# Performance work log

Hardware: AMD Instinct MI355X
Metric: run time of the kernel (lower is better)

The kernel has to match this reference:

```python
import jax, jax.numpy as jnp
from jax import lax
import numpy as np

D_MODEL = 2048
BATCH = 1
SEQ = 8192
DEPTH = 4
DEC_BATCH = 8
DEC_SEQ = 64
PAST_LEN = 1024

CHUNK = 64
Q_BLOCK = 128
N_MIXERS = 3
HEAD_DIM = 128
ATTN_HEADS = 12
ATTN_W = ATTN_HEADS * HEAD_DIM
N_MEM = 256
MEM_HEADS = 4
MEM_W = MEM_HEADS * HEAD_DIM
GLA_HEADS = 4
GLA_DK = 192
GLA_DV = 384
GLA_KW = GLA_HEADS * GLA_DK
GLA_VW = GLA_HEADS * GLA_DV
GLA_RANK = 16
GLA_GATE_TEMP = 16.0
D_FF = 4 * D_MODEL
RMS_EPS = 1e-6
FOX_COLS = (ATTN_W, ATTN_W, ATTN_W, ATTN_HEADS, MEM_W)
SB_COLS = (ATTN_W, ATTN_W, ATTN_W, MEM_W)
GLA_COLS = (GLA_KW, GLA_KW, GLA_VW, GLA_VW, GLA_RANK, MEM_W)
N_FOX = len(range(0, DEPTH, N_MIXERS))
N_SB = len(range(1, DEPTH, N_MIXERS))
N_GLA = len(range(2, DEPTH, N_MIXERS))


def rmsnorm(x, g):
    xf = x.astype(jnp.float32)
    y = xf * lax.rsqrt(jnp.mean(jnp.square(xf), axis=-1, keepdims=True) + RMS_EPS)
    return (y * g.astype(jnp.float32)).astype(x.dtype)


def split_cols(z, sizes):
    return jnp.split(z, [int(c) for c in np.cumsum(sizes)[:-1]], axis=-1)


def heads(a, n, d):
    return a.reshape(a.shape[0], a.shape[1], n, d)


def query_blocks(a, nb):
    return jnp.swapaxes(a.reshape(a.shape[0], nb, Q_BLOCK, *a.shape[2:]), 0, 1)


def unblock(a):
    return jnp.swapaxes(a, 0, 1).reshape(a.shape[1], -1, *a.shape[3:])


def fox_attend(q, k, v, fq, fk, q_pos, k_pos):
    s = jnp.einsum('bqhd,bkhd->bhqk', q, k, preferred_element_type=jnp.float32) * (HEAD_DIM ** -0.5)
    bias = jnp.swapaxes(fq, 1, 2)[:, :, :, None] - jnp.swapaxes(fk, 1, 2)[:, :, None, :]
    s = jnp.where(k_pos[None, :] <= q_pos[:, None], s + bias, -jnp.inf)
    p = jax.nn.softmax(s, axis=-1)
    return jnp.einsum('bhqk,bkhd->bqhd', p.astype(v.dtype), v)


def sb_attend(q, k, v, q_pos, k_pos):
    z = jnp.einsum('bqhd,bkhd->bhqk', q, k, preferred_element_type=jnp.float32) * (HEAD_DIM ** -0.5)
    mask = k_pos[None, :] < q_pos[:, None]
    sp = jnp.where(mask, jax.nn.softplus(z), 0.0)
    after = lax.cumsum(sp, axis=3, reverse=True) - sp
    a = jnp.where(mask, jnp.exp(jax.nn.log_sigmoid(z) - after), 0.0)
    return jnp.einsum('bhqk,bkhd->bqhd', a.astype(v.dtype), v)


def fox_mixer(h, w_in, b_f, past):
    B, T, _ = h.shape
    q, k, v, f_logit, q_mem = split_cols(h @ w_in, FOX_COLS)
    q, k, v = (heads(a, ATTN_HEADS, HEAD_DIM) for a in (q, k, v))
    logf = jax.nn.log_sigmoid((f_logit + b_f).astype(jnp.float32))
    if past is None:
        F = jnp.cumsum(logf, axis=1)
        pos = jnp.arange(T)
        nb = T // Q_BLOCK

        def block(args):
            qb, fb, pb = args
            return fox_attend(qb, k, v, fb, F, pb, pos)

        o = unblock(lax.map(block, (query_blocks(q, nb), query_blocks(F, nb), pos.reshape(nb, Q_BLOCK))))
    else:
        pk, pv, plogf = past
        P = pk.shape[1]
        F = jnp.cumsum(jnp.concatenate([plogf.astype(jnp.float32), logf], axis=1), axis=1)
        o = fox_attend(q, jnp.concatenate([pk, k], axis=1), jnp.concatenate([pv, v], axis=1),
                       F[:, P:], F, P + jnp.arange(T), jnp.arange(P + T))
    return o.reshape(B, T, ATTN_W), q_mem, (k, v, logf.astype(h.dtype))


def sb_mixer(h, w_in, past):
    B, T, _ = h.shape
    q, k, v, q_mem = split_cols(h @ w_in, SB_COLS)
    q, k, v = (heads(a, ATTN_HEADS, HEAD_DIM) for a in (q, k, v))
    if past is None:
        pos = jnp.arange(T)
        nb = T // Q_BLOCK

        def block(args):
            qb, pb = args
            return sb_attend(qb, k, v, pb, pos)

        o = unblock(lax.map(block, (query_blocks(q, nb), pos.reshape(nb, Q_BLOCK))))
    else:
        pk, pv = past
        P = pk.shape[1]
        o = sb_attend(q, jnp.concatenate([pk, k], axis=1), jnp.concatenate([pv, v], axis=1),
                      P + jnp.arange(T), jnp.arange(P + T))
    return o.reshape(B, T, ATTN_W), q_mem, (k, v)


def gla_recurrence(q, k, v, log_a, S0):
    B, T, H, dk = q.shape
    C = min(CHUNK, T)
    n = T // C
    causal = jnp.tril(jnp.ones((C, C), dtype=bool))[None, :, :, None, None]

    def chunks(a):
        return jnp.swapaxes(a.astype(jnp.float32).reshape(B, n, C, *a.shape[2:]), 0, 1)

    def step(S, xs):
        qc, kc, vc, gc = xs
        G = jnp.cumsum(gc, axis=1)
        o_inter = jnp.einsum('bthk,bhkv->bthv', qc * jnp.exp(G), S)
        decay = jnp.exp(jnp.where(causal, G[:, :, None] - G[:, None, :], -jnp.inf))
        A = jnp.einsum('bthk,bshk,btshk->bhts', qc, kc, decay)
        o_intra = jnp.einsum('bhts,bshv->bthv', A, vc)
        G_last = G[:, -1]
        S_new = jnp.exp(G_last)[..., None] * S + jnp.einsum(
            'bshk,bshv->bhkv', kc * jnp.exp(G_last[:, None] - G), vc)
        return S_new, o_inter + o_intra

    S, o = lax.scan(step, S0.astype(jnp.float32), (chunks(q), chunks(k), chunks(v), chunks(log_a)))
    return unblock(o), S.astype(S0.dtype)


def gla_mixer(h, w_in, w_gate2, b_gate, b_r, norm_g, S0):
    B, T, _ = h.shape
    q, k, v, r, g_low, q_mem = split_cols(h @ w_in, GLA_COLS)
    log_a = jax.nn.log_sigmoid((g_low @ w_gate2 + b_gate).astype(jnp.float32)) / GLA_GATE_TEMP
    o, S = gla_recurrence(heads(q, GLA_HEADS, GLA_DK) * (GLA_DK ** -0.5), heads(k, GLA_HEADS, GLA_DK),
                          heads(v, GLA_HEADS, GLA_DV), heads(log_a, GLA_HEADS, GLA_DK), S0)
    o = rmsnorm(o.astype(h.dtype), norm_g).reshape(B, T, GLA_VW) * jax.nn.silu(r + b_r)
    return o, q_mem, S


def memory_kv(mem, g, w_kv):
    B, M, _ = mem.shape
    mk, mv = jnp.split(rmsnorm(mem, g) @ w_kv, 2, axis=-1)
    return mk.reshape(B, M, MEM_HEADS, HEAD_DIM), mv.reshape(B, M, MEM_HEADS, HEAD_DIM)


def memory_attend(q_mem, mk, mv):
    B, T, _ = q_mem.shape
    q = heads(q_mem, MEM_HEADS, HEAD_DIM)
    s = jnp.einsum('bqhd,bmhd->bhqm', q, mk, preferred_element_type=jnp.float32) * (HEAD_DIM ** -0.5)
    p = jax.nn.softmax(s, axis=-1)
    return jnp.einsum('bhqm,bmhd->bqhd', p.astype(mv.dtype), mv).reshape(B, T, MEM_W)


def squared_relu_mlp(h, w_up, w_down):
    return jnp.square(jax.nn.relu(h @ w_up)) @ w_down


def setup_inputs(seed: int = 0) -> dict:
    key = jax.random.key(seed)
    ks = jax.random.split(key, 32)
    D = D_MODEL

    def nrm(i, shape, scale):
        return jax.random.normal(ks[i], shape, jnp.float32) * scale

    return {
        'x_prompt': nrm(0, (BATCH, SEQ, D), 1.0),
        'x_sample': nrm(1, (DEC_BATCH, DEC_SEQ, D), 1.0),
        'cache_fox_k': nrm(2, (N_FOX, DEC_BATCH, PAST_LEN, ATTN_HEADS, HEAD_DIM), 1.0),
        'cache_fox_v': nrm(3, (N_FOX, DEC_BATCH, PAST_LEN, ATTN_HEADS, HEAD_DIM), 1.0),
        'cache_fox_logf': jax.nn.log_sigmoid(2.0 + nrm(4, (N_FOX, DEC_BATCH, PAST_LEN, ATTN_HEADS), 1.0)),
        'cache_sb_k': nrm(5, (N_SB, DEC_BATCH, PAST_LEN, ATTN_HEADS, HEAD_DIM), 1.0),
        'cache_sb_v': nrm(6, (N_SB, DEC_BATCH, PAST_LEN, ATTN_HEADS, HEAD_DIM), 1.0),
        'state_gla': nrm(7, (N_GLA, DEC_BATCH, GLA_HEADS, GLA_DK, GLA_DV), 0.5),
        'cache_mem_k': nrm(8, (DEPTH, DEC_BATCH, N_MEM, MEM_HEADS, HEAD_DIM), 1.0),
        'cache_mem_v': nrm(9, (DEPTH, DEC_BATCH, N_MEM, MEM_HEADS, HEAD_DIM), 1.0),
        'mem_prompt': nrm(10, (BATCH, N_MEM, D), 1.0),
        'norm_mix_g': 1.0 + nrm(11, (DEPTH, D), 0.02),
        'norm_mlp_g': 1.0 + nrm(12, (DEPTH, D), 0.02),
        'norm_mem_g': 1.0 + nrm(13, (DEPTH, D), 0.02),
        'norm_final_g': 1.0 + nrm(14, (D,), 0.02),
        'w_mem_kv': nrm(15, (DEPTH, D, 2 * MEM_W), D ** -0.5),
        'w_in_fox': nrm(16, (N_FOX, D, sum(FOX_COLS)), D ** -0.5),
        'b_forget': jax.random.uniform(ks[17], (N_FOX, ATTN_HEADS), jnp.float32, 0.0, 4.0),
        'w_out_fox': nrm(18, (N_FOX, ATTN_W + MEM_W, D), (ATTN_W + MEM_W) ** -0.5),
        'w_in_sb': nrm(19, (N_SB, D, sum(SB_COLS)), D ** -0.5),
        'w_out_sb': nrm(20, (N_SB, ATTN_W + MEM_W, D), (ATTN_W + MEM_W) ** -0.5),
        'w_in_gla': nrm(21, (N_GLA, D, sum(GLA_COLS)), D ** -0.5),
        'w_gate2_gla': nrm(22, (N_GLA, GLA_RANK, GLA_KW), GLA_RANK ** -0.5),
        'b_gate_gla': nrm(23, (N_GLA, GLA_KW), 0.1),
        'b_outgate_gla': nrm(24, (N_GLA, GLA_VW), 0.02),
        'norm_gla_g': 1.0 + nrm(25, (N_GLA, GLA_HEADS, GLA_DV), 0.02),
        'w_out_gla': nrm(26, (N_GLA, GLA_VW + MEM_W, D), (GLA_VW + MEM_W) ** -0.5),
        'w_up': nrm(27, (DEPTH, D, D_FF), D ** -0.5),
        'w_down': nrm(28, (DEPTH, D_FF, D), D_FF ** -0.5),
    }


def reference(x_prompt, x_sample, cache_fox_k, cache_fox_v, cache_fox_logf, cache_sb_k, cache_sb_v,
              state_gla, cache_mem_k, cache_mem_v, mem_prompt, norm_mix_g, norm_mlp_g, norm_mem_g,
              norm_final_g, w_mem_kv, w_in_fox, b_forget, w_out_fox, w_in_sb, w_out_sb, w_in_gla,
              w_gate2_gla, b_gate_gla, b_outgate_gla, norm_gla_g, w_out_gla, w_up, w_down):

    def trunk(x, sample):
        fox_st, sb_st, gla_st, mem_st = [], [], [], []
        for i in range(DEPTH):
            kind, j = i % N_MIXERS, i // N_MIXERS
            h = rmsnorm(x, norm_mix_g[i])
            if sample:
                mk, mv = cache_mem_k[i], cache_mem_v[i]
            else:
                mk, mv = memory_kv(mem_prompt, norm_mem_g[i], w_mem_kv[i])
                mem_st.append((mk, mv))
            if kind == 0:
                past = (cache_fox_k[j], cache_fox_v[j], cache_fox_logf[j]) if sample else None
                o, q_mem, st = fox_mixer(h, w_in_fox[j], b_forget[j], past)
                fox_st.append(st)
                w_out = w_out_fox[j]
            elif kind == 1:
                past = (cache_sb_k[j], cache_sb_v[j]) if sample else None
                o, q_mem, st = sb_mixer(h, w_in_sb[j], past)
                sb_st.append(st)
                w_out = w_out_sb[j]
            else:
                S0 = state_gla[j] if sample else jnp.zeros((x.shape[0], GLA_HEADS, GLA_DK, GLA_DV), x.dtype)
                o, q_mem, st = gla_mixer(h, w_in_gla[j], w_gate2_gla[j], b_gate_gla[j], b_outgate_gla[j],
                                         norm_gla_g[j], S0)
                gla_st.append(st)
                w_out = w_out_gla[j]
            x = x + jnp.concatenate([o, memory_attend(q_mem, mk, mv)], axis=-1) @ w_out
            x = x + squared_relu_mlp(rmsnorm(x, norm_mlp_g[i]), w_up[i], w_down[i])
        return rmsnorm(x, norm_final_g), fox_st, sb_st, gla_st, mem_st

    y_prompt, fox_p, sb_p, gla_p, mem_p = trunk(x_prompt, False)
    y_sample, fox_s, sb_s, gla_s, _ = trunk(x_sample, True)

    def stack(sts, n):
        return jnp.stack([st[n] for st in sts])

    return (y_prompt, y_sample,
            stack(fox_p, 0), stack(fox_p, 1), stack(fox_p, 2),
            stack(sb_p, 0), stack(sb_p, 1), jnp.stack(gla_p),
            stack(mem_p, 0), stack(mem_p, 1),
            stack(fox_s, 0), stack(fox_s, 1), stack(fox_s, 2),
            stack(sb_s, 0), stack(sb_s, 1), jnp.stack(gla_s))
```

## Files before the change

kernel.hip:

```cpp
#include <hip/hip_runtime.h>
#include <hip/hip_bf16.h>
#include <cstdio>
#include <cstdint>

#define MK_PER_PHASE 0
#ifndef MK_PER_PHASE
#define MK_PER_PHASE 0
#endif

constexpr int DM = 2048, TP = 8192, TS = 512, MT = TP + TS, NB = 8, CSEQ = 64, PAST = 1024, SKS = PAST + CSEQ;
constexpr int HD = 128, NH = 12, AW = NH * HD, MEMW = 512, NMEM = 256, MH = 4;
constexpr int GH = 4, GDK = 192, GDV = 384, GKW = GH * GDK, GVW = GH * GDV, GRANK = 16;
constexpr int DFF = 8192, ZLD = 5376, NLAYER = 4;
constexpr int NCHUNK = TP / 64 + NB;
constexpr float RMS_EPS = 1e-6f;

constexpr size_t O_YP = 0;
constexpr size_t O_YS = O_YP + (size_t)TP * DM;
constexpr size_t O_FKP = O_YS + (size_t)TS * DM;
constexpr size_t O_FVP = O_FKP + (size_t)2 * TP * AW;
constexpr size_t O_FLP = O_FVP + (size_t)2 * TP * AW;
constexpr size_t O_SKP = O_FLP + (size_t)2 * TP * NH;
constexpr size_t O_SVP = O_SKP + (size_t)TP * AW;
constexpr size_t O_GSP = O_SVP + (size_t)TP * AW;
// ... 152 lines not shown
#pragma unroll
        for (int m = 0; m < 4; ++m) { const f32x4* p = (const f32x4*)(rss + (size_t)(row0 + ai * HALF + m * 16) * 32 + fq * 8); a[ai][m] = p[0]; b[ai][m] = p[1]; }
#pragma unroll
    for (int ai = 0; ai < 2; ++ai)
#pragma unroll
        for (int m = 0; m < 4; ++m) { const f32x4 v = a[ai][m] + b[ai][m]; float s = (v[0] + v[1]) + (v[2] + v[3]); s += __shfl_xor(s, 16); s += __shfl_xor(s, 32); rs[ai][m] = rsqrtf(s * (1.0f / DM) + RMS_EPS); }
}
struct EpiIn {
    static constexpr bool PERM = true, AFTER_DRAIN = false;
    bf16_t* z; const float* rss; float* out; bf16_t* kvb; bf16_t* mkvb; const float* bfg; int kind, j;
    __device__ __forceinline__ void operator()(const f32x4 (&acc)[2][2][4][2], const Unit& u, int wr, int wc, int fr, int fq) const {
        const int row0 = u.pm * BM + wr * 64 + fr, colt = u.pn * BM, col0 = colt + wc * 32 + 8 * fq;
        if (u.g != 0) {
            const int e = u.g - 1; const bool isv = colt >= MEMW; float* of = out + (isv ? O_MVP : O_MKP) + (size_t)e * NMEM * MEMW; bf16_t* ob = mkvb + (size_t)e * NMEM * 1024;
#pragma unroll
            for (int ai = 0; ai < 2; ++ai)
#pragma unroll
                for (int m = 0; m < 4; ++m) { const int row = row0 + ai * HALF + m * 16;
#pragma unroll
                    for (int bj = 0; bj < 2; ++bj) { const int c = col0 + bj * HALF; const f32x4 v0 = acc[ai][bj][m][0], v1 = acc[ai][bj][m][1];
                        *(u32x4*)(ob + (size_t)row * 1024 + c) = pack8u(v0, v1);
                        float* o = of + (size_t)row * MEMW + (c - (isv ? MEMW : 0)); *(f32x4*)o = v0; *(f32x4*)(o + 4) = v1; } }
            return;
        }
        float rs[2][4]; row_rstd8(rss, row0, fq, rs);
        const bool kt = kind != 2 && colt >= AW && colt < 2 * AW, vt = kind != 2 && colt >= 2 * AW && colt < 3 * AW, smp = u.pm >= TP / BM;
        const int cbase = kt ? AW : 2 * AW;
        const size_t ocache = kind == 0 ? (smp ? (kt ? O_FKS : O_FVS) + (size_t)j * TS * AW : (kt ? O_FKP : O_FVP) + (size_t)j * TP * AW) : (smp ? (kt ? O_SKS : O_SVS) : (kt ? O_SKP : O_SVP));
        float* oc = out + ocache; bf16_t* kvs = kvb + (kt ? 0 : KVS_ONE / 2);
        const bool lft = kind == 0 && colt == 5120 && wc == 0 && fq < 2;
        float* lfo = out + (smp ? O_FLS + (size_t)j * TS * NH : O_FLP + (size_t)j * TP * NH);
#pragma unroll
        for (int ai = 0; ai < 2; ++ai)
#pragma unroll
            for (int m = 0; m < 4; ++m) { const int row = row0 + ai * HALF + m * 16, rr = smp ? row - TP : row; const float sc = rs[ai][m];
#pragma unroll
                for (int bj = 0; bj < 2; ++bj) { const int c = col0 + bj * HALF; const f32x4 v0 = acc[ai][bj][m][0] * sc, v1 = acc[ai][bj][m][1] * sc; const u32x4 w = pack8u(v0, v1);
                    *(u32x4*)(z + (size_t)row * ZLD + c) = w;
                    if (kt || vt) { const int cc = c - cbase; float* o = oc + (size_t)rr * AW + cc; *(f32x4*)o = v0; *(f32x4*)(o + 4) = v1;
                        if (smp) *(u32x4*)(kvs + ((size_t)(rr >> 6) * SKS + PAST + (rr & 63)) * AW + cc) = w; }
                    if (lft && bj == 0) {
                        float* o = lfo + (size_t)rr * NH;
#pragma unroll
                        for (int e = 0; e < 8; ++e) { const int h = 8 * fq + e; if (h < NH) o[h] = log_sigmoidf((e < 4 ? v0[e & 3] : v1[e & 3]) + bfg[h]); } } } }
    }
};
struct EpiRes {
    static constexpr bool PERM = true, AFTER_DRAIN = false;
    float* x; bf16_t* xb; float* rss;
    __device__ __forceinline__ void operator()(const f32x4 (&acc)[2][2][4][2], const Unit& u, int wr, int wc, int fr, int fq) const {
        const int row0 = u.pm * BM + wr * 64 + fr, col0 = u.pn * BM + wc * 32 + 8 * fq;
#pragma unroll
        for (int ai = 0; ai < 2; ++ai)
#pragma unroll
            for (int m = 0; m < 4; ++m) { const int row = row0 + ai * HALF + m * 16; float ss = 0.f;
#pragma unroll
                for (int bj = 0; bj < 2; ++bj) { float* p = x + (size_t)row * DM + col0 + bj * HALF;
                    const f32x4 a = *(const f32x4*)p + acc[ai][bj][m][0], b = *(const f32x4*)(p + 4) + acc[ai][bj][m][1];
                    *(f32x4*)p = a; *(f32x4*)(p + 4) = b; *(u32x4*)(xb + (size_t)row * DM + col0 + bj * HALF) = pack8u(a, b);
                    ss += (a[0] * a[0] + a[1] * a[1]) + (a[2] * a[2] + a[3] * a[3]) + (b[0] * b[0] + b[1] * b[1]) + (b[2] * b[2] + b[3] * b[3]); }
                ss += __shfl_xor(ss, 16); ss += __shfl_xor(ss, 32);
                if (fq == 0) rss[(size_t)row * 32 + u.pn * 4 + wc] = ss;
                if (m & 1) asm volatile("" ::: "memory"); }
    }
};
struct EpiUp {
    static constexpr bool PERM = true, AFTER_DRAIN = false;
    bf16_t* o; const float* rss;
    __device__ __forceinline__ void operator()(const f32x4 (&acc)[2][2][4][2], const Unit& u, int wr, int wc, int fr, int fq) const {
        const int row0 = u.pm * BM + wr * 64 + fr, col0 = u.pn * BM + wc * 32 + 8 * fq;
        float rs[2][4]; row_rstd8(rss, row0, fq, rs);
#pragma unroll
        for (int ai = 0; ai < 2; ++ai)
#pragma unroll
            for (int m = 0; m < 4; ++m) { const int row = row0 + ai * HALF + m * 16; const float sc = rs[ai][m];
#pragma unroll
                for (int bj = 0; bj < 2; ++bj) { f32x4 v0 = acc[ai][bj][m][0] * sc, v1 = acc[ai][bj][m][1] * sc;
#pragma unroll
                    for (int e = 0; e < 4; ++e) { const float a = fmaxf(v0[e], 0.f), b = fmaxf(v1[e], 0.f); v0[e] = a * a; v1[e] = b * b; }
                    *(u32x4*)(o + (size_t)row * DFF + col0 + bj * HALF) = pack8u(v0, v1); } }
    }
};

template <class Epi>
__device__ __forceinline__ void gemm_phase(LAS unsigned char* lds, const int K, const int lda, const int ldb, const Sched& S, const Epi& E, const int tid) {
    const int wid = __builtin_amdgcn_readfirstlane(tid >> 6), lane = tid & 63, wr = wid >> 2, wc = wid & 3, fr = lane & 15, fq = lane >> 4;
    const int nt = K / BK;
    unsigned voffA[2], voffB[2];
#pragma unroll
    for (int i = 0; i < 2; ++i) { int R, C; stage_rc(tid * 16 + i * 8192, R, C); const int Rb = Epi::PERM ? ((R & ~31) + perm32(R & 31)) : R;
        voffA[i] = (unsigned)(R * lda + C) * 2u; voffB[i] = (unsigned)(Rb * ldb + C) * 2u; }
    const size_t kstep = (size_t)(BK * 2);
    const size_t hstepA = (size_t)HALF * lda * 2, hstepB = (size_t)HALF * ldb * 2;
    const unsigned ldsw = (unsigned)wid * 1024u;
    const int aoff = lds_byte(wr * 64 + fr, fq * 8), boff = lds_byte(wc * 32 + fr, fq * 8);
#define PG8_SA(b, h) (((b) * 2 + (h)) * HTB)
#define PG8_SB(b, h) ((4 + (b) * 2 + (h)) * HTB)
#define PG8_STAGE(bufoff, gbase, voff) do { _Pragma("unroll") for (int _i = 0; _i < 2; ++_i) \
        __builtin_amdgcn_global_load_lds((const unsigned*)((const char*)(gbase) + (voff)[_i]), (LAS unsigned*)(lds + (bufoff) + ldsw + _i * 8192), 16, 0, 0); } while (0)
#define PG8_LDA(dst, b, h) do { _Pragma("unroll") for (int m = 0; m < 4; ++m) _Pragma("unroll") for (int k = 0; k < 2; ++k) dst[m][k] = *(const LAS bf16x8*)(lds + PG8_SA(b, h) + aoff + m * 2048 + k * 1024); } while (0)
#define PG8_LDB(dst, b, h) do { _Pragma("unroll") for (int n = 0; n < 2; ++n) _Pragma("unroll") for (int k = 0; k < 2; ++k) dst[n][k] = *(const LAS bf16x8*)(lds + PG8_SB(b, h) + boff + n * 2048 + k * 1024); } while (0)
#define PG8_MMA(ai, bj, At, Bt) do { __builtin_amdgcn_s_setprio(1); _Pragma("unroll") for (int m = 0; m < 4; ++m) _Pragma("unroll") for (int n = 0; n < 2; ++n) _Pragma("unroll") for (int k = 0; k < 2; ++k) \
        acc[ai][bj][m][n] = __builtin_amdgcn_mfma_f32_16x16x32_bf16(Bt[n][k], At[m][k], acc[ai][bj][m][n], 0, 0, 0); __builtin_amdgcn_s_setprio(0); } while (0)
#define PG8_WAIT_V(n) asm volatile("s_waitcnt vmcnt(" #n ")" ::: "memory")
#define PG8_WAIT_L(n) asm volatile("s_waitcnt lgkmcnt(" #n ")" ::: "memory")
#define PG8_BAR __builtin_amdgcn_s_barrier()
#define PG8_SCHED __builtin_amdgcn_sched_barrier(0)
    Unit cur, nxt; int ui = 0;
    if (!S.next(0, cur)) return;
    f32x4 acc[2][2][4][2];
#pragma unroll
    for (int a = 0; a < 2; ++a)
#pragma unroll
        for (int b = 0; b < 2; ++b)
#pragma unroll
            for (int m = 0; m < 4; ++m)
#pragma unroll
                for (int n = 0; n < 2; ++n) acc[a][b][m][n] = (f32x4){0.f, 0.f, 0.f, 0.f};
    bf16x8 At[4][2], B0[2][2], B1[2][2];
    const char* cA = cur.A; const char* cB = cur.B;
    PG8_STAGE(PG8_SB(0, 0), cB, voffB); PG8_STAGE(PG8_SB(0, 1), cB + hstepB, voffB); PG8_STAGE(PG8_SA(0, 0), cA, voffA); PG8_STAGE(PG8_SA(0, 1), cA + hstepA, voffA);
    if (wr == 1) PG8_BAR;
    PG8_WAIT_V(2); PG8_BAR;
    PG8_STAGE(PG8_SB(1, 0), cB + kstep, voffB); PG8_STAGE(PG8_SA(1, 0), cA + kstep, voffA); PG8_STAGE(PG8_SB(1, 1), cB + hstepB + kstep, voffB);
    PG8_WAIT_V(6); PG8_BAR;
    for (;;) {
        const bool has_next = S.next(ui + 1, nxt);
        const char* nA = has_next ? nxt.A : cA; const char* nB = has_next ? nxt.B : cB;
        for (int t = 0; t < nt; t += 2) {
            const bool last = (t == nt - 2);
            const char* a1 = cA + (size_t)(t + 1) * kstep;
            const char* a2 = last ? nA : cA + (size_t)(t + 2) * kstep; const char* b2 = last ? nB : cB + (size_t)(t + 2) * kstep;
            const char* a3 = a2 + kstep; const char* b3 = b2 + kstep;
            PG8_LDB(B0, 0, 0); PG8_LDB(B1, 0, 1); PG8_SCHED; PG8_LDA(At, 0, 0); PG8_STAGE(PG8_SA(1, 1), a1 + hstepA, voffA);
            PG8_WAIT_V(8); PG8_WAIT_L(0); PG8_BAR; PG8_MMA(0, 0, At, B0); PG8_MMA(0, 1, At, B1); PG8_BAR; PG8_SCHED;
            PG8_LDA(At, 0, 1); PG8_STAGE(PG8_SB(0, 0), b2, voffB); PG8_STAGE(PG8_SB(0, 1), b2 + hstepB, voffB); PG8_STAGE(PG8_SA(0, 0), a2, voffA);
            PG8_WAIT_V(8); PG8_WAIT_L(0); PG8_BAR; PG8_MMA(1, 0, At, B0); PG8_MMA(1, 1, At, B1); PG8_BAR; PG8_SCHED;
            PG8_LDB(B0, 1, 0); PG8_LDB(B1, 1, 1); PG8_SCHED; PG8_LDA(At, 1, 0); PG8_STAGE(PG8_SA(0, 1), a2 + hstepA, voffA);
            PG8_WAIT_V(8); PG8_WAIT_L(0); PG8_BAR; PG8_MMA(0, 0, At, B0); PG8_MMA(0, 1, At, B1); PG8_BAR; PG8_SCHED;
            PG8_LDA(At, 1, 1); PG8_STAGE(PG8_SB(1, 0), b3, voffB); PG8_STAGE(PG8_SB(1, 1), b3 + hstepB, voffB); PG8_STAGE(PG8_SA(1, 0), a3, voffA);
            PG8_WAIT_V(8); PG8_WAIT_L(0); PG8_BAR; PG8_MMA(1, 0, At, B0); PG8_MMA(1, 1, At, B1); PG8_BAR; PG8_SCHED;
        }
        if (wr == 0) PG8_BAR;
        E(acc, cur, wr, wc, fr, fq);
        if (!has_next) break;
#pragma unroll
        for (int a = 0; a < 2; ++a)
#pragma unroll
            for (int b = 0; b < 2; ++b)
#pragma unroll
                for (int m = 0; m < 4; ++m)
#pragma unroll
                    for (int n = 0; n < 2; ++n) acc[a][b][m][n] = (f32x4){0.f, 0.f, 0.f, 0.f};
        cur = nxt; cA = nA; cB = nB; ++ui;
        if (wr == 1) PG8_BAR;
    }
    PG8_WAIT_V(0);
    PG8_BAR;
#undef PG8_SA
#undef PG8_SB
#undef PG8_STAGE
#undef PG8_LDA
#undef PG8_LDB
#undef PG8_MMA
#undef PG8_WAIT_V
#undef PG8_WAIT_L
#undef PG8_BAR
#undef PG8_SCHED
// ... 418 lines not shown
#pragma unroll
        for (int r = 0; r < 16; ++r) { const int t = mt * 32 + att::crow(r, hi), s = nt * 32 + l32; const float v = (s <= t) ? a[r] : 0.f; Ab[t * KP + s] = (bf16_t)(cvtpk(v, 0.f) & 0xffffu); }
    }
    __syncthreads();
    const int mt = wid & 1, nt = wid >> 1;
    f32x16 oacc[3];
    const float* Sb = UT + (size_t)(c * GH + h) * GDV * GDK;
#pragma unroll
    for (int vs = 0; vs < 3; ++vs) {
        for (int it = tid; it < 128 * 24; it += 512) { const int v = it / 24, kb = (it % 24) * 8; const float* p = Sb + (size_t)(vs * 128 + v) * GDK + kb;
            *(u32x4*)(ST + v * QP + kb) = pack8u(*(const f32x4*)p, *(const f32x4*)(p + 4)); }
        for (int it = tid; it < 64 * 16; it += 512) { const int s = it & 63, vb = it >> 6; const u32x4 w = *(const u32x4*)(z + (size_t)(row0 + s) * ZLD + ZV + h * GDV + vs * 128 + vb * 8);
#pragma unroll
            for (int i = 0; i < 4; ++i) { VT[(vb * 8 + 2 * i) * KP + s] = (bf16_t)(w[i] & 0xffffu); VT[(vb * 8 + 2 * i + 1) * KP + s] = (bf16_t)(w[i] >> 16); } }
        __syncthreads();
        f32x16 a = f32x16{};
#pragma unroll
        for (int ks = 0; ks < 12; ++ks) { const bf16x8 x = *(const bf16x8*)(Qp + (mt * 32 + l32) * QP + ks * 16 + hi * 8), y = *(const bf16x8*)(ST + (nt * 32 + l32) * QP + ks * 16 + hi * 8);
            a = __builtin_amdgcn_mfma_f32_32x32x16_bf16(x, y, a, 0, 0, 0); }
#pragma unroll
        for (int ks = 0; ks < 4; ++ks) { const bf16x8 x = *(const bf16x8*)(Ab + (mt * 32 + l32) * KP + ks * 16 + hi * 8), y = *(const bf16x8*)(VT + (nt * 32 + l32) * KP + ks * 16 + hi * 8);
            a = __builtin_amdgcn_mfma_f32_32x32x16_bf16(x, y, a, 0, 0, 0); }
        oacc[vs] = a;
        __syncthreads();
    }
#pragma unroll
    for (int r = 0; r < 16; ++r) { float q = oacc[0][r] * oacc[0][r] + oacc[1][r] * oacc[1][r] + oacc[2][r] * oacc[2][r];
        q += __shfl_xor(q, 1); q += __shfl_xor(q, 2); q += __shfl_xor(q, 4); q += __shfl_xor(q, 8); q += __shfl_xor(q, 16);
        if (l32 == 0) RS[(mt * 32 + att::crow(r, hi)) * 4 + nt] = q; }
    __syncthreads();
#pragma unroll
    for (int r = 0; r < 16; ++r) { const int t = mt * 32 + att::crow(r, hi); const f32x4 q4 = *(const f32x4*)(RS + t * 4);
        const float rstd = rsqrtf(((q4[0] + q4[1]) + (q4[2] + q4[3])) * (1.0f / GDV) + RMS_EPS);
#pragma unroll
        for (int vs = 0; vs < 3; ++vs) { const int cv = h * GDV + vs * 128 + nt * 32 + l32;
            const float gate = bf2f(z[(size_t)(row0 + t) * ZLD + ZR + cv]) + br[cv]; const float sg = gate / (1.f + __expf(-gate));
            const float val = oacc[vs][r] * rstd * ng[cv] * sg; const float vn = __shfl_xor(val, 1);
            if ((l32 & 1) == 0) *(unsigned*)(oc + (size_t)(row0 + t) * DM + cv) = cvtpk(val, vn); } }
    __syncthreads();
}
}

__device__ __forceinline__ int in_rowmap(int kind, int c) {
    if (kind == 0) return c < 4608 ? c : (c < 4620 ? 5120 + (c - 4608) : 4608 + (c - 4620));
    if (kind == 2) return c < 4608 ? c : (c < 4624 ? 5120 + (c - 4608) : 4608 + (c - 4624));
    return c;
}
__device__ __forceinline__ void tr_item(const float* W, int K, int N, bf16_t* WT, int kind, const float* gain, float* scr, int item, int lane) {
    const int nblk = (N + 31) >> 5, kb = item / nblk, nb = item - kb * nblk, k0 = 64 * kb, n0 = 32 * nb;
    const int nn = n0 + (lane & 31); const bool ok = nn < N;
    const float* src = W + (size_t)(k0 + (lane >> 5)) * N + (ok ? nn : 0);
    float v[32];
#pragma unroll
    for (int i = 0; i < 32; ++i) v[i] = src[(size_t)(2 * i) * N];
    if (gain) {
#pragma unroll
        for (int i = 0; i < 32; ++i) v[i] *= gain[k0 + 2 * i + (lane >> 5)];
    }
#pragma unroll
    for (int i = 0; i < 32; ++i) scr[(2 * i + (lane >> 5)) * 33 + (lane & 31)] = ok ? v[i] : 0.f;
    LDS_WAIT(); asm volatile("" ::: "memory");
    const int c = lane & 7;
#pragma unroll
    for (int j = 0; j < 4; ++j) { const int n = (lane >> 3) + 8 * j; const float* s = scr + (8 * c) * 33 + n;
        if (n0 + n < N) { u32x4 o; o[0] = cvtpk(s[0 * 33], s[1 * 33]); o[1] = cvtpk(s[2 * 33], s[3 * 33]); o[2] = cvtpk(s[4 * 33], s[5 * 33]); o[3] = cvtpk(s[6 * 33], s[7 * 33]);
            *(u32x4*)(WT + (size_t)in_rowmap(kind, n0 + n) * K + k0 + 8 * c) = o; } }
    LDS_WAIT(); asm volatile("" ::: "memory");
}
template <int NF4>
__device__ __forceinline__ void cvt_row2(const float* s0, bf16_t* d0, const float* s1, bf16_t* d1, int lane) {
    f32x4 a[NF4], b[NF4];
#pragma unroll
    for (int q = 0; q < NF4; ++q) { a[q] = *(const f32x4*)(s0 + q * 256 + lane * 4); b[q] = *(const f32x4*)(s1 + q * 256 + lane * 4); }
#pragma unroll
    for (int q = 0; q < NF4; ++q) { u32x2 w = {cvtpk(a[q][0], a[q][1]), cvtpk(a[q][2], a[q][3])}; *(u32x2*)(d0 + q * 256 + lane * 4) = w;
        u32x2 x = {cvtpk(b[q][0], b[q][1]), cvtpk(b[q][2], b[q][3])}; *(u32x2*)(d1 + q * 256 + lane * 4) = x; }
}

#ifndef EN_MASK
#define EN_MASK 0xFFFF
#endif
#define EN(k) ((EN_MASK >> (k)) & 1)
struct Args { const float* in[29]; float* out; unsigned char* ws; int ph_lo, ph_hi; };
constexpr int PH_FINAL = 1 + 7 * NLAYER, PH_END = PH_FINAL + 1;
constexpr int PT_OFF = MISC_OFF + 256;
__device__ __forceinline__ unsigned long long ptab_raw(const char* lds, int k) {
    const unsigned long long v = ((const unsigned long long*)(lds + PT_OFF))[k];
    const unsigned l = __builtin_amdgcn_readfirstlane((unsigned)v), h = __builtin_amdgcn_readfirstlane((unsigned)(v >> 32));
    return ((unsigned long long)h << 32) | l;
}
#define PIN(k) ((const float*)(const GAS float*)ptab_raw(lds, (k)))
#define POUT() ((float*)(GAS float*)ptab_raw(lds, 29))
#define PWS() ((unsigned char*)(GAS unsigned char*)ptab_raw(lds, 30))

__global__ void __launch_bounds__(512, 2) trunk_fwd(Args args) {
    extern __shared__ __attribute__((aligned(16))) unsigned char lds_raw[];
    char* lds = (char*)lds_raw;
    volatile LAS unsigned* MISC = (volatile LAS unsigned*)((LAS unsigned char*)lds_raw + MISC_OFF);
    for (int u = threadIdx.x; u < 64; u += 512) MISC[u] = 0u;
    if (threadIdx.x < 29) ((unsigned long long*)(lds + PT_OFF))[threadIdx.x] = (unsigned long long)args.in[threadIdx.x];
    if (threadIdx.x == 29) ((unsigned long long*)(lds + PT_OFF))[29] = (unsigned long long)args.out;
    if (threadIdx.x == 30) ((unsigned long long*)(lds + PT_OFF))[30] = (unsigned long long)args.ws;
    const int g_wave = __builtin_amdgcn_readfirstlane(threadIdx.x >> 6);
    __syncthreads();
    const int G = gridDim.x, bx = blockIdx.x, vcu = (G % 8 == 0) ? (bx % 8) * (G / 8) + bx / 8 : bx;
#if !MK_PER_PHASE
    const XcdBarrier bar = xcd_barrier_post((unsigned*)(args.ws + WS_CTL) + CW_BAR, MISC + 8);
#define GRID_BAR() xcd_barrier(bar)
#else
#define GRID_BAR() do { } while (0)
#endif
    const int lo = args.ph_lo, hi = args.ph_hi;
#define IN(k) (lo <= (k) && (k) < hi)
#define SEAM(k) do { if ((k) + 1 < hi) GRID_BAR(); } while (0)
#define WSP(T, off) ((T*)(ws + (off)))

    if (EN(0) && IN(0)) {
        unsigned char* ws = PWS();
        const int tid = opaque_tid(), lane = tid & 63, wave = tid >> 6, gw = vcu * 8 + wave, NGW = G * 8;
        float* scr = (float*)(lds + wave * 16384);
        for (int L = 0; L < NLAYER; ++L) {
            const int kind = L % 3, j = L / 3;
            const float* win = kind == 0 ? PIN(16) + (size_t)j * DM * 5132 : (kind == 1 ? PIN(19) : PIN(21)); const int nin = kind == 0 ? 5132 : (kind == 1 ? 5120 : 5136);
            const float* wout = kind == 0 ? PIN(18) + (size_t)j * DM * DM : (kind == 1 ? PIN(20) : PIN(26));
            for (int it = gw; it < 32 * ((nin + 31) / 32); it += NGW) tr_item(win, DM, nin, WSP(bf16_t, WS_WIN) + (size_t)L * ZLD * DM, kind, PIN(11) + L * DM, scr, it, lane);
            for (int it = gw; it < 32 * 64; it += NGW) tr_item(wout, DM, DM, WSP(bf16_t, WS_WOUT) + (size_t)L * DM * DM, 1, nullptr, scr, it, lane);
            for (int it = gw; it < 32 * 256; it += NGW) tr_item(PIN(27) + (size_t)L * DM * DFF, DM, DFF, WSP(bf16_t, WS_WUP) + (size_t)L * DFF * DM, 1, PIN(12) + L * DM, scr, it, lane);
            for (int it = gw; it < 128 * 64; it += NGW) tr_item(PIN(28) + (size_t)L * DFF * DM, DFF, DM, WSP(bf16_t, WS_WDN) + (size_t)L * DM * DFF, 1, nullptr, scr, it, lane);
            for (int it = gw; it < 32 * 32; it += NGW) tr_item(PIN(15) + (size_t)L * DM * 1024, DM, 1024, WSP(bf16_t, WS_WMKV) + (size_t)L * 1024 * DM, 1, nullptr, scr, it, lane);
        }
        { const float* xp = PIN(0); const float* xs = PIN(1); float* X = WSP(float, WS_X); bf16_t* XB = WSP(bf16_t, WS_XB); float* RSA = WSP(float, WS_RSS);
        for (int m = gw; m < MT; m += NGW) {
            const float* src = m < TP ? xp + (size_t)m * DM : xs + (size_t)(m - TP) * DM; float ss = 0.f;
#pragma unroll
            for (int q = 0; q < 8; ++q) { const int o = q * 256 + lane * 4; const f32x4 v = *(const f32x4*)(src + o); *(f32x4*)(X + (size_t)m * DM + o) = v;
                u32x2 w = {cvtpk(v[0], v[1]), cvtpk(v[2], v[3])}; *(u32x2*)(XB + (size_t)m * DM + o) = w; ss += (v[0] * v[0] + v[1] * v[1]) + (v[2] * v[2] + v[3] * v[3]); }
            ss = wave_sum(ss);
            if (lane < 32) RSA[(size_t)m * 32 + lane] = lane == 0 ? ss : 0.f;
        } }
        { const float* mp = PIN(10); const float* gm = PIN(13); bf16_t* MEMH = WSP(bf16_t, WS_MEMH);
        for (int it = gw; it < NLAYER * NMEM; it += NGW) { const int i = it / NMEM, r = it % NMEM; const float* src = mp + (size_t)r * DM; const float* g = gm + (size_t)i * DM;
            f32x4 v[8]; float ss = 0.f;
#pragma unroll
            for (int q = 0; q < 8; ++q) { v[q] = *(const f32x4*)(src + q * 256 + lane * 4); ss += (v[q][0] * v[q][0] + v[q][1] * v[q][1]) + (v[q][2] * v[q][2] + v[q][3] * v[q][3]); }
            const float rstd = rsqrtf(wave_sum(ss) * (1.0f / DM) + RMS_EPS);
#pragma unroll
            for (int q = 0; q < 8; ++q) { const f32x4 gg = *(const f32x4*)(g + q * 256 + lane * 4); u32x2 w = {cvtpk(v[q][0] * rstd * gg[0], v[q][1] * rstd * gg[1]), cvtpk(v[q][2] * rstd * gg[2], v[q][3] * rstd * gg[3])};
                *(u32x2*)(MEMH + ((size_t)i * NMEM + r) * DM + q * 256 + lane * 4) = w; } } }
        { const float* ck = PIN(2); const float* cv = PIN(3); bf16_t* KVF = WSP(bf16_t, WS_KVF);
        for (int it = gw; it < 2 * NB * PAST; it += NGW) { const int jj = it / (NB * PAST), r = it % (NB * PAST); const size_t so = ((size_t)jj * NB * PAST + r) * AW, dof = ((size_t)(r / PAST) * SKS + (r % PAST)) * AW;
            cvt_row2<6>(ck + so, KVF + (size_t)(2 * jj) * (KVS_ONE / 2) + dof, cv + so, KVF + (size_t)(2 * jj + 1) * (KVS_ONE / 2) + dof, lane); } }
        { const float* ck = PIN(5); const float* cv = PIN(6); bf16_t* KVS = WSP(bf16_t, WS_KVS);
        for (int r = gw; r < NB * PAST; r += NGW) { const size_t so = (size_t)r * AW, dof = ((size_t)(r / PAST) * SKS + (r % PAST)) * AW;
            cvt_row2<6>(ck + so, KVS + dof, cv + so, KVS + KVS_ONE / 2 + dof, lane); } }
        { const float* ck = PIN(8); const float* cv = PIN(9); bf16_t* MEMC = WSP(bf16_t, WS_MEMC);
        for (int it = gw; it < NLAYER * NB * NMEM; it += NGW) { const int L = it / (NB * NMEM), r = it % (NB * NMEM); const size_t so = ((size_t)L * NB * NMEM + r) * MEMW, dof = (size_t)r * MEMW;
            cvt_row2<2>(ck + so, MEMC + (size_t)(2 * L) * (MEMC_ONE / 2) + dof, cv + so, MEMC + (size_t)(2 * L + 1) * (MEMC_ONE / 2) + dof, lane); } }
        SEAM(0);
    }

    for (int L = 0; L < NLAYER; ++L) {
        const int kind = L % 3, j = L / 3, base = 1 + 7 * L;
        if (EN(1) && IN(base + 0)) {
            unsigned char* ws = PWS();
            const int tid = opaque_tid();
            pg8::Sched S; S.nM = MT / 256; S.nN = kind == 1 ? 20 : 21; S.nwg = S.nM * S.nN; S.G = G; S.c = bx; S.nextra = L == 0 ? 16 : 0;
            S.A = (const char*)WSP(bf16_t, WS_XB); S.B = (const char*)(WSP(bf16_t, WS_WIN) + (size_t)L * ZLD * DM); S.tA = (size_t)256 * DM * 2; S.tB = (size_t)256 * DM * 2;
            S.Ae = (const char*)WSP(bf16_t, WS_MEMH); S.Be = (const char*)WSP(bf16_t, WS_WMKV); S.tAe = (size_t)NMEM * DM * 2; S.tBe = (size_t)256 * DM * 2;
            pg8::EpiIn E; E.z = WSP(bf16_t, WS_Z); E.rss = WSP(float, WS_RSS); E.out = POUT(); E.mkvb = WSP(bf16_t, WS_MKVB); E.kind = kind; E.j = j;
            E.kvb = kind == 0 ? WSP(bf16_t, WS_KVF) + (size_t)(2 * j) * (KVS_ONE / 2) : WSP(bf16_t, WS_KVS); E.bfg = PIN(17) + j * NH;
            pg8::gemm_phase<pg8::EpiIn>((LAS unsigned char*)lds_raw, DM, DM, DM, S, E, tid);
            SEAM(base + 0);
        }
        if (IN(base + 1) && kind != 0) {
            unsigned char* ws = PWS();
            if (EN(2) && kind == 1) {
                bf16_t* Z = WSP(bf16_t, WS_Z); bf16_t* OC = WSP(bf16_t, WS_OC); bf16_t* KVS = WSP(bf16_t, WS_KVS);
                for (int n = vcu; n < 480; n += G) { att::Blk b; b.ldq = ZLD; b.ldo = DM; b.bmode = 0; b.lf0 = b.lf1 = nullptr; b.n0 = 0;
                    if (n < 384) { const int h = n / 32, qb = n % 32; b.Q = Z + (size_t)qb * 256 * ZLD + h * HD; b.K = Z + AW + h * HD; b.V = Z + 2 * AW + h * HD; b.ldkv = ZLD;
                        b.O = OC + (size_t)qb * 256 * DM + h * HD; b.P0 = qb * 256; b.skv = TP; b.nrows = 256; }
                    else { const int m = n - 384, bb = m / NH, h = m % NH; b.Q = Z + (size_t)(TP + bb * 64) * ZLD + h * HD; b.K = KVS + (size_t)bb * SKS * AW + h * HD; b.V = KVS + KVS_ONE / 2 + (size_t)bb * SKS * AW + h * HD; b.ldkv = AW;
                        b.O = OC + (size_t)(TP + bb * 64) * DM + h * HD; b.P0 = PAST; b.skv = SKS; b.nrows = 64; }
                    att::sb_block(b, lds, g_wave); }
            } else if (EN(3) && kind == 2) {
                for (int u = vcu; u < NCHUNK * GH; u += G) gla::g1_unit(u / GH, u % GH, WSP(bf16_t, WS_Z), PIN(22), PIN(23), WSP(float, WS_GU), WSP(float, WS_GDEC), lds, g_wave);
            }
            SEAM(base + 1);
        }
        if (EN(4) && IN(base + 2) && kind == 2) {
            unsigned char* ws = PWS();
            const int tid = opaque_tid();
            if (vcu < 144) gla::g2_tile(vcu, WSP(float, WS_GU), WSP(float, WS_GDEC), PIN(7), POUT() + O_GSP, POUT() + O_GSS, lds, tid);
            SEAM(base + 2);
        }
        if (IN(base + 3)) {
            unsigned char* ws = PWS();
            if (EN(5) && kind == 2) for (int u = vcu; u < NCHUNK * GH; u += G) gla::g3_unit(u / GH, u % GH, WSP(bf16_t, WS_Z), PIN(22), PIN(23), WSP(float, WS_GU), PIN(25), PIN(24), WSP(bf16_t, WS_OC), lds, g_wave);
            const float* outp = POUT(); const float* lfc = PIN(4);
            auto get = [&](int i, att::Blk& b) -> bool {
                int type, a0, a1;
                if (kind == 0) {
                    if (vcu < 192) { if (i > 1) return false; type = 0; a0 = vcu / 16; a1 = i == 0 ? vcu % 16 : 31 - vcu % 16; }
                    else { if (i > 3) return false; const int s = (vcu - 192) + 64 * i; if (s < 96) { type = 1; a0 = s / NH; a1 = s % NH; } else if (s < 224) { type = 2; a0 = (s - 96) / 32; a1 = (s - 96) % 32; } else { type = 3; a0 = (s - 224) / MH; a1 = (s - 224) % MH; } }
                } else { const int n = vcu + G * i; if (n >= 160) return false; if (n < 128) { type = 2; a0 = n / 32; a1 = n % 32; } else { type = 3; a0 = (n - 128) / MH; a1 = (n - 128) % MH; } }
                bf16_t* Z = WSP(bf16_t, WS_Z); bf16_t* OC = WSP(bf16_t, WS_OC);
                b.ldq = ZLD; b.ldo = DM; b.lf0 = b.lf1 = nullptr; b.n0 = 0; b.bmode = 0;
                if (type == 0) { const int h = a0, qb = a1; b.Q = Z + (size_t)qb * 256 * ZLD + h * HD; b.K = Z + AW + h * HD; b.V = Z + 2 * AW + h * HD; b.ldkv = ZLD; b.O = OC + (size_t)qb * 256 * DM + h * HD;
                    b.P0 = qb * 256; b.skv = TP; b.nrows = 256; b.bmode = 1; b.lf0 = outp + O_FLP + (size_t)j * TP * NH + h; b.n0 = 1 << 30; }
                else if (type == 1) { const int bb = a0, h = a1; const bf16_t* fk = WSP(bf16_t, WS_KVF) + (size_t)(2 * j) * (KVS_ONE / 2);
                    b.Q = Z + (size_t)(TP + bb * 64) * ZLD + h * HD; b.K = fk + (size_t)bb * SKS * AW + h * HD; b.V = fk + KVS_ONE / 2 + (size_t)bb * SKS * AW + h * HD; b.ldkv = AW;
                    b.O = OC + (size_t)(TP + bb * 64) * DM + h * HD; b.P0 = PAST; b.skv = SKS; b.nrows = 64; b.bmode = 1; b.lf0 = lfc + ((size_t)j * NB + bb) * PAST * NH + h; b.n0 = PAST; b.lf1 = outp + O_FLS + (size_t)j * TS * NH + (size_t)bb * 64 * NH + h; }
                else if (type == 2) { const int h4 = a0, qb = a1; const bf16_t* mkb = WSP(bf16_t, WS_MKVB) + (size_t)L * NMEM * 1024;
                    b.Q = Z + (size_t)qb * 256 * ZLD + 4608 + h4 * HD; b.K = mkb + h4 * HD; b.V = mkb + MEMW + h4 * HD; b.ldkv = 1024; b.O = OC + (size_t)qb * 256 * DM + AW + h4 * HD;
                    b.P0 = 1 << 20; b.skv = NMEM; b.nrows = 256; }
                else { const int bb = a0, h4 = a1; const bf16_t* mck = WSP(bf16_t, WS_MEMC) + (size_t)(2 * L) * (MEMC_ONE / 2);
                    b.Q = Z + (size_t)(TP + bb * 64) * ZLD + 4608 + h4 * HD; b.K = mck + (size_t)bb * NMEM * MEMW + h4 * HD; b.V = mck + MEMC_ONE / 2 + (size_t)bb * NMEM * MEMW + h4 * HD; b.ldkv = MEMW;
                    b.O = OC + (size_t)(TP + bb * 64) * DM + AW + h4 * HD; b.P0 = 1 << 20; b.skv = NMEM; b.nrows = 64; }
                return true;
            };
            att::Blk cur, nxt;
            if (EN(6) && get(0, cur)) {
                att::Seam S; att::att_prime(cur, lds, S, g_wave);
                for (int i = 0;; ++i) { const bool more = get(i + 1, nxt); if (!more) nxt = cur;
                    att::prepare_bias(cur, lds, g_wave); att::att_block(cur, nxt, lds, S, g_wave);
                    if (!more) break; cur = nxt; }
            }
            SEAM(base + 3);
        }
        if (EN(7) && IN(base + 4)) {
            unsigned char* ws = PWS();
            const int tid = opaque_tid();
            pg8::Sched S; S.nM = MT / 256; S.nN = DM / 256; S.nwg = S.nM * S.nN; S.G = G; S.c = bx; S.nextra = 0;
            S.A = (const char*)WSP(bf16_t, WS_OC); S.B = (const char*)(WSP(bf16_t, WS_WOUT) + (size_t)L * DM * DM); S.tA = (size_t)256 * DM * 2; S.tB = (size_t)256 * DM * 2; S.Ae = S.Be = nullptr; S.tAe = S.tBe = 0;
            pg8::EpiRes E{WSP(float, WS_X), WSP(bf16_t, WS_XB), WSP(float, WS_RSS) + (size_t)MT * 32};
            pg8::gemm_phase<pg8::EpiRes>((LAS unsigned char*)lds_raw, DM, DM, DM, S, E, tid);
            SEAM(base + 4);
        }
        if (EN(8) && IN(base + 5)) {
            unsigned char* ws = PWS();
            const int tid = opaque_tid();
            pg8::Sched S; S.nM = MT / 256; S.nN = DFF / 256; S.nwg = S.nM * S.nN; S.G = G; S.c = bx; S.nextra = 0;
            S.A = (const char*)WSP(bf16_t, WS_XB); S.B = (const char*)(WSP(bf16_t, WS_WUP) + (size_t)L * DFF * DM); S.tA = (size_t)256 * DM * 2; S.tB = (size_t)256 * DM * 2; S.Ae = S.Be = nullptr; S.tAe = S.tBe = 0;
            pg8::EpiUp E{WSP(bf16_t, WS_U), WSP(float, WS_RSS) + (size_t)MT * 32};
            pg8::gemm_phase<pg8::EpiUp>((LAS unsigned char*)lds_raw, DM, DM, DM, S, E, tid);
            SEAM(base + 5);
        }
        if (EN(9) && IN(base + 6)) {
            unsigned char* ws = PWS();
            const int tid = opaque_tid();
            pg8::Sched S; S.nM = MT / 256; S.nN = DM / 256; S.nwg = S.nM * S.nN; S.G = G; S.c = bx; S.nextra = 0;
            S.A = (const char*)WSP(bf16_t, WS_U); S.B = (const char*)(WSP(bf16_t, WS_WDN) + (size_t)L * DM * DFF); S.tA = (size_t)256 * DFF * 2; S.tB = (size_t)256 * DFF * 2; S.Ae = S.Be = nullptr; S.tAe = S.tBe = 0;
            pg8::EpiRes E{WSP(float, WS_X), WSP(bf16_t, WS_XB), WSP(float, WS_RSS)};
            pg8::gemm_phase<pg8::EpiRes>((LAS unsigned char*)lds_raw, DFF, DFF, DFF, S, E, tid);
            SEAM(base + 6);
        }
    }
    if (EN(10) && IN(PH_FINAL)) {
        unsigned char* ws = PWS(); float* out = POUT();
        const int tid = opaque_tid(), lane = tid & 63, wave = tid >> 6, gw = vcu * 8 + wave, NGW = G * 8;
        const float* g = PIN(14); const float* X = WSP(float, WS_X); const float* RSA = WSP(float, WS_RSS);
        for (int m = gw; m < MT; m += NGW) {
            const float rstd = rsqrtf(wave_sum(lane < 32 ? RSA[(size_t)m * 32 + lane] : 0.f) * (1.0f / DM) + RMS_EPS); float* dst = m < TP ? out + O_YP + (size_t)m * DM : out + O_YS + (size_t)(m - TP) * DM;
#pragma unroll
            for (int q = 0; q < 8; ++q) { const int o = q * 256 + lane * 4; const f32x4 v = *(const f32x4*)(X + (size_t)m * DM + o), gg = *(const f32x4*)(g + o); *(f32x4*)(dst + o) = v * rstd * gg; }
        }
    }
#undef IN
#undef SEAM
#undef GRID_BAR
}

extern "C" void kernel_launch(void* const* d_in, const int* in_sizes, int n_in, void* d_out, int out_size, void* d_ws, size_t ws_size, hipStream_t stream) {
    static int grid = 0;
    if (grid == 0) {
        if (n_in != 29 || (size_t)out_size != O_END || ws_size < WS_END) { fprintf(stderr, "kernel_launch: unexpected shapes (n_in %d, out %d vs %zu, ws %zu vs %zu); nothing launched\n", n_in, out_size, (size_t)O_END, ws_size, (size_t)WS_END); grid = -1; return; }
        int dev = 0, cus = 0, per_cu = 0;
        if (hipGetDevice(&dev) != hipSuccess || hipDeviceGetAttribute(&cus, hipDeviceAttributeMultiprocessorCount, dev) != hipSuccess) { grid = -1; return; }
        if (hipFuncSetAttribute((const void*)trunk_fwd, hipFuncAttributeMaxDynamicSharedMemorySize, LDS_BYTES) != hipSuccess) { fprintf(stderr, "kernel_launch: hipFuncSetAttribute failed\n"); grid = -1; return; }
        if (hipOccupancyMaxActiveBlocksPerMultiprocessor(&per_cu, (const void*)trunk_fwd, 512, LDS_BYTES) != hipSuccess || per_cu < 1) fprintf(stderr, "kernel_launch: occupancy query reports %d workgroups per CU\n", per_cu);
        (void)hipGetLastError();
        grid = cus;
    }
    if (grid < 0) return;
    if (hipMemsetAsync((char*)d_ws + WS_CTL, 0, CTL_BYTES, stream) != hipSuccess) return;
    Args a{};
    for (int i = 0; i < 29; ++i) a.in[i] = (const float*)d_in[i];
    a.out = (float*)d_out; a.ws = (unsigned char*)d_ws;
#if MK_PER_PHASE
    for (int p = 0; p < PH_END; ++p) {
        if (p >= 1 && p < PH_FINAL) { const int L = (p - 1) / 7, q = (p - 1) % 7, kind = L % 3; if ((q == 1 && kind == 0) || (q == 2 && kind != 2)) continue; }
        a.ph_lo = p; a.ph_hi = p + 1;
        hipLaunchKernelGGL(trunk_fwd, dim3(grid), dim3(512), LDS_BYTES, stream, a);
#ifdef PROBE_REPEAT_PHASE
        if (p == PROBE_REPEAT_PHASE) hipLaunchKernelGGL(trunk_fwd, dim3(grid), dim3(512), LDS_BYTES, stream, a);
#endif
    }
#else
    a.ph_lo = 0; a.ph_hi = PH_END;
    hipLaunchKernelGGL(trunk_fwd, dim3(grid), dim3(512), LDS_BYTES, stream, a);
#endif
}
```

Baseline: 5.515 ms.

## Split-K the sample rows of out-proj and down-proj GEMMs with reduction phase

The out-projection and MLP down-projection GEMMs are split: prompt rows keep the regular tiled schedule, while the 512 sample rows are computed with a split-K schedule (8 or 16 K-slices) that writes fp32 partials to a workspace. A new reduction phase then sums the partials into the residual, refreshes the bf16 copy and recomputes row sums of squares. The aim is to fill the grid with more work units for the small sample tail, which otherwise leaves many CUs idle. In exchange it adds two extra grid barriers per layer and extra partial-sum memory traffic.

```diff
diff --git a/kernel.hip b/kernel.hip
--- a/kernel.hip
+++ b/kernel.hip
@@ -258,8 +258,30 @@
     }
 };
 
-template <class Epi>
-__device__ __forceinline__ void gemm_phase(LAS unsigned char* lds, const int K, const int lda, const int ldb, const Sched& S, const Epi& E, const int tid) {
+struct SchedSplit {
+    int S, nu, G, c; const char* A; const char* B; size_t tA, tB, kbytes;
+    __device__ __forceinline__ bool next(int i, Unit& u) const {
+        const int e = i * G + c; if (e >= nu) return false;
+        const int tile = e / S, sp = e - tile * S; u.pm = TP / BM + (tile >> 3); u.pn = tile & 7; u.g = sp;
+        u.A = A + (size_t)u.pm * tA + (size_t)sp * kbytes; u.B = B + (size_t)u.pn * tB + (size_t)sp * kbytes; return true;
+    }
+};
+struct EpiPart {
+    static constexpr bool PERM = true, AFTER_DRAIN = false;
+    float* part;
+    __device__ __forceinline__ void operator()(const f32x4 (&acc)[2][2][4][2], const Unit& u, int wr, int wc, int fr, int fq) const {
+        const int row0 = (u.pm - TP / BM) * BM + wr * 64 + fr, col0 = u.pn * BM + wc * 32 + 8 * fq; float* base = part + (size_t)u.g * TS * DM;
+#pragma unroll
+        for (int ai = 0; ai < 2; ++ai)
+#pragma unroll
+            for (int m = 0; m < 4; ++m) { const int row = row0 + ai * HALF + m * 16;
+#pragma unroll
+                for (int bj = 0; bj < 2; ++bj) { float* p = base + (size_t)row * DM + col0 + bj * HALF; *(f32x4*)p = acc[ai][bj][m][0]; *(f32x4*)(p + 4) = acc[ai][bj][m][1]; } }
+    }
+};
+
+template <class Epi, class Sch>
+__device__ __forceinline__ void gemm_phase(LAS unsigned char* lds, const int K, const int lda, const int ldb, const Sch& S, const Epi& E, const int tid) {
     const int wid = __builtin_amdgcn_readfirstlane(tid >> 6), lane = tid & 63, wr = wid >> 2, wc = wid & 3, fr = lane & 15, fq = lane >> 4;
     const int nt = K / BK;
     unsigned voffA[2], voffB[2];
@@ -844,7 +866,8 @@
 #endif
 #define EN(k) ((EN_MASK >> (k)) & 1)
 struct Args { const float* in[29]; float* out; unsigned char* ws; int ph_lo, ph_hi; };
-constexpr int PH_FINAL = 1 + 7 * NLAYER, PH_END = PH_FINAL + 1;
+constexpr int PPL = 9;
+constexpr int PH_FINAL = 1 + PPL * NLAYER, PH_END = PH_FINAL + 1;
 constexpr int PT_OFF = MISC_OFF + 256;
 __device__ __forceinline__ unsigned long long ptab_raw(const char* lds, int k) {
     const unsigned long long v = ((const unsigned long long*)(lds + PT_OFF))[k];
@@ -922,7 +945,7 @@
     }
 
     for (int L = 0; L < NLAYER; ++L) {
-        const int kind = L % 3, j = L / 3, base = 1 + 7 * L;
+        const int kind = L % 3, j = L / 3, base = 1 + PPL * L;
         if (EN(1) && IN(base + 0)) {
             unsigned char* ws = PWS();
             const int tid = opaque_tid();
@@ -931,7 +954,7 @@
             S.Ae = (const char*)WSP(bf16_t, WS_MEMH); S.Be = (const char*)WSP(bf16_t, WS_WMKV); S.tAe = (size_t)NMEM * DM * 2; S.tBe = (size_t)256 * DM * 2;
             pg8::EpiIn E; E.z = WSP(bf16_t, WS_Z); E.rss = WSP(float, WS_RSS); E.out = POUT(); E.mkvb = WSP(bf16_t, WS_MKVB); E.kind = kind; E.j = j;
             E.kvb = kind == 0 ? WSP(bf16_t, WS_KVF) + (size_t)(2 * j) * (KVS_ONE / 2) : WSP(bf16_t, WS_KVS); E.bfg = PIN(17) + j * NH;
-            pg8::gemm_phase<pg8::EpiIn>((LAS unsigned char*)lds_raw, DM, DM, DM, S, E, tid);
+            pg8::gemm_phase<pg8::EpiIn, pg8::Sched>((LAS unsigned char*)lds_raw, DM, DM, DM, S, E, tid);
             SEAM(base + 0);
         }
         if (IN(base + 1) && kind != 0) {
@@ -989,32 +1012,49 @@
             }
             SEAM(base + 3);
         }
-        if (EN(7) && IN(base + 4)) {
+        for (int q = 4; q <= 8; ++q) {
+            if (!IN(base + q)) continue;
             unsigned char* ws = PWS();
-            const int tid = opaque_tid();
-            pg8::Sched S; S.nM = MT / 256; S.nN = DM / 256; S.nwg = S.nM * S.nN; S.G = G; S.c = bx; S.nextra = 0;
-            S.A = (const char*)WSP(bf16_t, WS_OC); S.B = (const char*)(WSP(bf16_t, WS_WOUT) + (size_t)L * DM * DM); S.tA = (size_t)256 * DM * 2; S.tB = (size_t)256 * DM * 2; S.Ae = S.Be = nullptr; S.tAe = S.tBe = 0;
-            pg8::EpiRes E{WSP(float, WS_X), WSP(bf16_t, WS_XB), WSP(float, WS_RSS) + (size_t)MT * 32};
-            pg8::gemm_phase<pg8::EpiRes>((LAS unsigned char*)lds_raw, DM, DM, DM, S, E, tid);
-            SEAM(base + 4);
-        }
-        if (EN(8) && IN(base + 5)) {
-            unsigned char* ws = PWS();
-            const int tid = opaque_tid();
-            pg8::Sched S; S.nM = MT / 256; S.nN = DFF / 256; S.nwg = S.nM * S.nN; S.G = G; S.c = bx; S.nextra = 0;
-            S.A = (const char*)WSP(bf16_t, WS_XB); S.B = (const char*)(WSP(bf16_t, WS_WUP) + (size_t)L * DFF * DM); S.tA = (size_t)256 * DM * 2; S.tB = (size_t)256 * DM * 2; S.Ae = S.Be = nullptr; S.tAe = S.tBe = 0;
-            pg8::EpiUp E{WSP(bf16_t, WS_U), WSP(float, WS_RSS) + (size_t)MT * 32};
-            pg8::gemm_phase<pg8::EpiUp>((LAS unsigned char*)lds_raw, DM, DM, DM, S, E, tid);
-            SEAM(base + 5);
-        }
-        if (EN(9) && IN(base + 6)) {
-            unsigned char* ws = PWS();
-            const int tid = opaque_tid();
-            pg8::Sched S; S.nM = MT / 256; S.nN = DM / 256; S.nwg = S.nM * S.nN; S.G = G; S.c = bx; S.nextra = 0;
-            S.A = (const char*)WSP(bf16_t, WS_U); S.B = (const char*)(WSP(bf16_t, WS_WDN) + (size_t)L * DM * DFF); S.tA = (size_t)256 * DFF * 2; S.tB = (size_t)256 * DFF * 2; S.Ae = S.Be = nullptr; S.tAe = S.tBe = 0;
-            pg8::EpiRes E{WSP(float, WS_X), WSP(bf16_t, WS_XB), WSP(float, WS_RSS)};
-            pg8::gemm_phase<pg8::EpiRes>((LAS unsigned char*)lds_raw, DFF, DFF, DFF, S, E, tid);
-            SEAM(base + 6);
+            const bool dn = q >= 7;
+            float* rssw = WSP(float, WS_RSS) + (dn ? 0 : (size_t)MT * 32);
+            const int SP = dn ? 16 : 8;
+            if (q == 4 || q == 7) {
+                if (EN(7)) {
+                const int tid = opaque_tid();
+                const int K = dn ? DFF : DM; const char* Ab = dn ? (const char*)WSP(bf16_t, WS_U) : (const char*)WSP(bf16_t, WS_OC);
+                const char* Bb = dn ? (const char*)(WSP(bf16_t, WS_WDN) + (size_t)L * DM * DFF) : (const char*)(WSP(bf16_t, WS_WOUT) + (size_t)L * DM * DM);
+                { pg8::Sched S; S.nM = TP / 256; S.nN = DM / 256; S.nwg = S.nM * S.nN; S.G = G; S.c = bx; S.nextra = 0;
+                  S.A = Ab; S.B = Bb; S.tA = (size_t)256 * K * 2; S.tB = (size_t)256 * K * 2; S.Ae = S.Be = nullptr; S.tAe = S.tBe = 0;
+                  pg8::EpiRes E{WSP(float, WS_X), WSP(bf16_t, WS_XB), rssw};
+                  pg8::gemm_phase<pg8::EpiRes, pg8::Sched>((LAS unsigned char*)lds_raw, K, K, K, S, E, tid); }
+                { pg8::SchedSplit S; S.S = SP; S.nu = 16 * SP; S.G = G; S.c = bx; S.A = Ab; S.B = Bb; S.tA = (size_t)256 * K * 2; S.tB = (size_t)256 * K * 2; S.kbytes = (size_t)(K / SP) * 2;
+                  pg8::EpiPart E{WSP(float, WS_GU)};
+                  pg8::gemm_phase<pg8::EpiPart, pg8::SchedSplit>((LAS unsigned char*)lds_raw, K / SP, K, K, S, E, tid); }
+                }
+            } else if (q == 5 || q == 8) {
+                if (EN(8)) {
+                const int tid = opaque_tid(), lane = tid & 63, wave = tid >> 6;
+                float* X = WSP(float, WS_X); bf16_t* XB = WSP(bf16_t, WS_XB); const float* part = WSP(float, WS_GU);
+                for (int r = vcu; r < TS; r += G) { const size_t o = (size_t)(TP + r) * DM + tid * 4; const float* pp = part + (size_t)r * DM + tid * 4;
+                    f32x4 a = *(const f32x4*)(X + o); f32x4 p[16];
+#pragma unroll
+                    for (int s = 0; s < 16; ++s) p[s] = s < SP ? *(const f32x4*)(pp + (size_t)s * TS * DM) : (f32x4){0.f, 0.f, 0.f, 0.f};
+#pragma unroll
+                    for (int s = 0; s < 16; ++s) a += p[s];
+                    *(f32x4*)(X + o) = a; u32x2 w = {cvtpk(a[0], a[1]), cvtpk(a[2], a[3])}; *(u32x2*)(XB + o) = w;
+                    const float ss = wave_sum((a[0] * a[0] + a[1] * a[1]) + (a[2] * a[2] + a[3] * a[3]));
+                    if (lane < 4) rssw[(size_t)(TP + r) * 32 + wave + 8 * lane] = lane == 0 ? ss : 0.f; }
+                }
+            } else {
+                if (EN(9)) {
+                const int tid = opaque_tid();
+                pg8::Sched S; S.nM = MT / 256; S.nN = DFF / 256; S.nwg = S.nM * S.nN; S.G = G; S.c = bx; S.nextra = 0;
+                S.A = (const char*)WSP(bf16_t, WS_XB); S.B = (const char*)(WSP(bf16_t, WS_WUP) + (size_t)L * DFF * DM); S.tA = (size_t)256 * DM * 2; S.tB = (size_t)256 * DM * 2; S.Ae = S.Be = nullptr; S.tAe = S.tBe = 0;
+                pg8::EpiUp E{WSP(bf16_t, WS_U), WSP(float, WS_RSS) + (size_t)MT * 32};
+                pg8::gemm_phase<pg8::EpiUp, pg8::Sched>((LAS unsigned char*)lds_raw, DM, DM, DM, S, E, tid);
+                }
+            }
+            SEAM(base + q);
         }
     }
     if (EN(10) && IN(PH_FINAL)) {
@@ -1050,7 +1090,7 @@
     a.out = (float*)d_out; a.ws = (unsigned char*)d_ws;
 #if MK_PER_PHASE
     for (int p = 0; p < PH_END; ++p) {
-        if (p >= 1 && p < PH_FINAL) { const int L = (p - 1) / 7, q = (p - 1) % 7, kind = L % 3; if ((q == 1 && kind == 0) || (q == 2 && kind != 2)) continue; }
+        if (p >= 1 && p < PH_FINAL) { const int L = (p - 1) / PPL, q = (p - 1) % PPL, kind = L % 3; if ((q == 1 && kind == 0) || (q == 2 && kind != 2)) continue; }
         a.ph_lo = p; a.ph_hi = p + 1;
         hipLaunchKernelGGL(trunk_fwd, dim3(grid), dim3(512), LDS_BYTES, stream, a);
 #ifdef PROBE_REPEAT_PHASE
```

After: 5.061 ms. 1.09x faster.
